# Kernel optimization log

Measured on AMD Instinct MI355X. Metric: run time of the kernel, lower is better.

Reference implementation:

```python
"""Hybrid bidirectional encoder trunk (DEPTH post-norm DeepNorm layers) applied with the same
weights to two request groups.

Inputs : x_prompt (BATCH, SEQ, D_MODEL), x_sample (DEC_BATCH, DEC_SEQ, D_MODEL), per-layer weights
         stacked along a leading DEPTH axis.
Outputs: (y_prompt (BATCH, SEQ, D_MODEL), y_sample (DEC_BATCH, DEC_SEQ, D_MODEL)).

Each layer:
  h   = x @ W_in                       single combined projection, columns split among head groups
  A   = 2-D neighbourhood attention    (4 heads, window min(8,ROWS) x 16, clamped, learned 2-D rel. bias)
  B   = grouped-query attention        (8 q heads / 2 kv heads, RMS-normed q,k, 2-D axial rotary)
  C   = chunked spatial gating (gMLP)  (4 channel groups, u * (W_s LN(v) + b) over 128-token chunks)
  x   = LN1(alpha * x + concat(A,B,C) @ W_out)
  x   = LN2(alpha * x + ExpertChoiceSwiGLU(x))
"""
import jax, jax.numpy as jnp
from jax import lax
import numpy as np

D_MODEL = 1024
BATCH = 4
SEQ = 4096
DEPTH = 4
DEC_BATCH = 16
DEC_SEQ = 4096

GRID_W = 64
HEAD_DIM = D_MODEL // 16
NA_HEADS = 4
NA_KH_MAX = 8
NA_KW = 16
GQA_HEADS = 8
GQA_KV_HEADS = 2
Q_BLOCK = 128
ROPE_THETA = 10000.0
SG_GROUPS = 4
SG_CHUNK = 128
NA_WIDTH = NA_HEADS * HEAD_DIM
GQA_WIDTH = GQA_HEADS * HEAD_DIM
KV_WIDTH = GQA_KV_HEADS * HEAD_DIM
SG_WIDTH = SG_GROUPS * HEAD_DIM
D_MIX = NA_WIDTH + GQA_WIDTH + SG_WIDTH
D_IN = 3 * NA_WIDTH + GQA_WIDTH + 2 * KV_WIDTH + 2 * SG_WIDTH
N_EXPERTS = 16
CAPACITY_FACTOR = 2
D_EXPERT = 2048
LN_EPS = 1e-5
QK_EPS = 1e-6
DN_ALPHA = (2 * DEPTH) ** 0.25
DN_BETA = (8 * DEPTH) ** -0.25


def layer_norm(x, g, b):
    xf = x.astype(jnp.float32)
    mu = jnp.mean(xf, -1, keepdims=True)
    var = jnp.mean(jnp.square(xf - mu), -1, keepdims=True)
    return ((xf - mu) * lax.rsqrt(var + LN_EPS) * g + b).astype(x.dtype)


def rms_norm(x, g):
    xf = x.astype(jnp.float32)
    return (xf * lax.rsqrt(jnp.mean(xf * xf, -1, keepdims=True) + QK_EPS) * g).astype(x.dtype)


def axial_rope_angles(S):
    t = jnp.arange(S)
    row = (t // GRID_W).astype(jnp.float32)
    col = (t % GRID_W).astype(jnp.float32)
    n_freq = HEAD_DIM // 4
    inv = ROPE_THETA ** (-jnp.arange(n_freq, dtype=jnp.float32) / n_freq)
    ang = jnp.concatenate([row[:, None] * inv, col[:, None] * inv], -1)
    return jnp.cos(ang), jnp.sin(ang)


def apply_rope(x, cos, sin):
    xf = x.astype(jnp.float32).reshape(*x.shape[:-1], HEAD_DIM // 2, 2)
    x0, x1 = xf[..., 0], xf[..., 1]
    c = cos[None, :, None, :]
    s = sin[None, :, None, :]
    out = jnp.stack([x0 * c - x1 * s, x0 * s + x1 * c], -1)
    return out.reshape(x.shape).astype(x.dtype)


def neighbourhood_attention(q, k, v, rpb):
    B, S, H, dh = q.shape
    rows = S // GRID_W
    kh = min(NA_KH_MAX, rows)
    qg = q.reshape(B, rows, GRID_W, H, dh)
    kg = k.reshape(B, rows, GRID_W, H, dh)
    vg = v.reshape(B, rows, GRID_W, H, dh)
    col = jnp.arange(GRID_W)
    col_start = jnp.clip(col - NA_KW // 2, 0, GRID_W - NA_KW)
    col_idx = col_start[:, None] + jnp.arange(NA_KW)[None, :]
    dcol = col_idx - col[:, None] + (NA_KW - 1)
    scale = HEAD_DIM ** -0.5

    def row_block(r):
        rs = jnp.clip(r - kh // 2, 0, rows - kh)
        qr = lax.dynamic_index_in_dim(qg, r, axis=1, keepdims=False)
        kb = lax.dynamic_slice_in_dim(kg, rs, kh, axis=1)
        vb = lax.dynamic_slice_in_dim(vg, rs, kh, axis=1)
        kn = kb[:, :, col_idx]
        vn = vb[:, :, col_idx]
        drow = rs + jnp.arange(kh) - r + (NA_KH_MAX - 1)
        bias = rpb[:, drow][:, :, dcol].transpose(0, 2, 1, 3)
        s = jnp.einsum('bwhd,biwjhd->bhwij', qr, kn,
                       preferred_element_type=jnp.float32) * scale + bias[None].astype(jnp.float32)
        p = jax.nn.softmax(s.reshape(B, H, GRID_W, kh * NA_KW), axis=-1)
        p = p.reshape(B, H, GRID_W, kh, NA_KW).astype(vn.dtype)
        return jnp.einsum('bhwij,biwjhd->bwhd', p, vn)

    o = lax.map(row_block, jnp.arange(rows))
    return jnp.moveaxis(o, 0, 1).reshape(B, S, H, dh)


def gqa_attention(q, k, v):
    B, S, H, dh = q.shape
    G = H // GQA_KV_HEADS
    nb = S // Q_BLOCK
    scale = HEAD_DIM ** -0.5
    qb = q.reshape(B, nb, Q_BLOCK, GQA_KV_HEADS, G, dh).transpose(1, 0, 2, 3, 4, 5)

    def block(qi):
        s = jnp.einsum('bqkgd,bskd->bkgqs', qi, k, preferred_element_type=jnp.float32) * scale
        p = jax.nn.softmax(s, axis=-1).astype(v.dtype)
        return jnp.einsum('bkgqs,bskd->bqkgd', p, v)

    o = lax.map(block, qb)
    return o.transpose(1, 0, 2, 3, 4, 5).reshape(B, S, H, dh)


def spatial_gating(u, v, w_s, b_s, g_v, b_v):
    B, S, G, c = v.shape
    vn = layer_norm(v, g_v, b_v)
    nc = S // SG_CHUNK
    vc = vn.reshape(B, nc, SG_CHUNK, G, c)
    mixed = jnp.einsum('gpq,bnqgc->bnpgc', w_s, vc) + b_s.T[None, None, :, :, None]
    return u * mixed.reshape(B, S, G, c)


def token_mixer(x, w_in, rpb, q_norm, k_norm, w_s, b_s, g_v, b_v, w_out, cos, sin):
    B, S, _ = x.shape
    h = x @ w_in
    sizes = (NA_WIDTH, NA_WIDTH, NA_WIDTH, GQA_WIDTH, KV_WIDTH, KV_WIDTH, SG_WIDTH, SG_WIDTH)
    points = [int(p) for p in np.cumsum(sizes)[:-1]]
    qa, ka, va, qb, kb, vb, uc, vc = jnp.split(h, points, axis=-1)

    def heads(t, n):
        return t.reshape(B, S, n, HEAD_DIM)

    ya = neighbourhood_attention(heads(qa, NA_HEADS), heads(ka, NA_HEADS), heads(va, NA_HEADS), rpb)
    qb = apply_rope(rms_norm(heads(qb, GQA_HEADS), q_norm), cos, sin)
    kb = apply_rope(rms_norm(heads(kb, GQA_KV_HEADS), k_norm), cos, sin)
    yb = gqa_attention(qb, kb, heads(vb, GQA_KV_HEADS))
    yc = spatial_gating(jax.nn.gelu(heads(uc, SG_GROUPS)), jax.nn.gelu(heads(vc, SG_GROUPS)),
                        w_s, b_s, g_v, b_v)
    y = jnp.concatenate([ya.reshape(B, S, NA_WIDTH), yb.reshape(B, S, GQA_WIDTH),
                         yc.reshape(B, S, SG_WIDTH)], axis=-1)
    return y @ w_out


def expert_choice_ffn(x, w_router, w_gate, w_up, w_down):
    B, S, D = x.shape
    n = B * S
    cap = CAPACITY_FACTOR * n // N_EXPERTS
    xt = x.reshape(n, D)
    aff = jax.nn.softmax((xt @ w_router).astype(jnp.float32), axis=-1)
    gate, idx = lax.top_k(aff.T, cap)
    xe = xt[idx]
    hid = jax.nn.silu(jnp.einsum('ecd,edf->ecf', xe, w_gate)) * jnp.einsum('ecd,edf->ecf', xe, w_up)
    ye = jnp.einsum('ecf,efd->ecd', hid, w_down) * gate[..., None].astype(x.dtype)
    out = jnp.zeros_like(xt).at[idx.reshape(-1)].add(ye.reshape(-1, D))
    return out.reshape(B, S, D)


def run_trunk(x, ln_in_g, ln_in_b, w_in, na_rpb, q_norm, k_norm, sg_w, sg_b, sg_ln_g, sg_ln_b,
              w_out, ln1_g, ln1_b, w_router, w_gate, w_up, w_down, ln2_g, ln2_b):
    S = x.shape[1]
    cos, sin = axial_rope_angles(S)
    x = layer_norm(x, ln_in_g, ln_in_b)
    for l in range(DEPTH):
        mix = token_mixer(x, w_in[l], na_rpb[l], q_norm[l], k_norm[l], sg_w[l], sg_b[l],
                          sg_ln_g[l], sg_ln_b[l], w_out[l], cos, sin)
        x = layer_norm(DN_ALPHA * x + mix, ln1_g[l], ln1_b[l])
        ffn = expert_choice_ffn(x, w_router[l], w_gate[l], w_up[l], w_down[l])
        x = layer_norm(DN_ALPHA * x + ffn, ln2_g[l], ln2_b[l])
    return x


def setup_inputs(seed: int = 0) -> dict:
    key = jax.random.key(seed)
    ks = jax.random.split(key, 21)
    f32 = jnp.float32

    def nrm(k, shape, scale):
        return jax.random.normal(k, shape, f32) * scale

    def gain(k, shape):
        return 1.0 + 0.02 * jax.random.normal(k, shape, f32)

    return {
        "x_prompt": nrm(ks[0], (BATCH, SEQ, D_MODEL), 1.0),
        "x_sample": nrm(ks[1], (DEC_BATCH, DEC_SEQ, D_MODEL), 1.0),
        "ln_in_g": gain(ks[2], (D_MODEL,)),
        "ln_in_b": nrm(ks[3], (D_MODEL,), 0.02),
        "w_in": nrm(ks[4], (DEPTH, D_MODEL, D_IN), D_MODEL ** -0.5),
        "na_rpb": nrm(ks[5], (DEPTH, NA_HEADS, 2 * NA_KH_MAX - 1, 2 * NA_KW - 1), 0.1),
        "q_norm": gain(ks[6], (DEPTH, HEAD_DIM)),
        "k_norm": gain(ks[7], (DEPTH, HEAD_DIM)),
        "sg_w": nrm(ks[8], (DEPTH, SG_GROUPS, SG_CHUNK, SG_CHUNK), SG_CHUNK ** -0.5),
        "sg_b": gain(ks[9], (DEPTH, SG_GROUPS, SG_CHUNK)),
        "sg_ln_g": gain(ks[10], (DEPTH, SG_GROUPS, HEAD_DIM)),
        "sg_ln_b": nrm(ks[11], (DEPTH, SG_GROUPS, HEAD_DIM), 0.02),
        "w_out": nrm(ks[12], (DEPTH, D_MIX, D_MODEL), DN_BETA * D_MIX ** -0.5),
        "ln1_g": gain(ks[13], (DEPTH, D_MODEL)),
        "ln1_b": nrm(ks[14], (DEPTH, D_MODEL), 0.02),
        "w_router": nrm(ks[15], (DEPTH, D_MODEL, N_EXPERTS), D_MODEL ** -0.5),
        "w_gate": nrm(ks[16], (DEPTH, N_EXPERTS, D_MODEL, D_EXPERT), D_MODEL ** -0.5),
        "w_up": nrm(ks[17], (DEPTH, N_EXPERTS, D_MODEL, D_EXPERT), D_MODEL ** -0.5),
        "w_down": nrm(ks[18], (DEPTH, N_EXPERTS, D_EXPERT, D_MODEL), DN_BETA * D_EXPERT ** -0.5),
        "ln2_g": gain(ks[19], (DEPTH, D_MODEL)),
        "ln2_b": nrm(ks[20], (DEPTH, D_MODEL), 0.02),
    }


def reference(x_prompt, x_sample, ln_in_g, ln_in_b, w_in, na_rpb, q_norm, k_norm, sg_w, sg_b,
              sg_ln_g, sg_ln_b, w_out, ln1_g, ln1_b, w_router, w_gate, w_up, w_down, ln2_g, ln2_b):
    y_prompt = run_trunk(x_prompt, ln_in_g, ln_in_b, w_in, na_rpb, q_norm, k_norm, sg_w, sg_b,
                         sg_ln_g, sg_ln_b, w_out, ln1_g, ln1_b, w_router, w_gate, w_up, w_down,
                         ln2_g, ln2_b)
    y_sample = run_trunk(x_sample, ln_in_g, ln_in_b, w_in, na_rpb, q_norm, k_norm, sg_w, sg_b,
                         sg_ln_g, sg_ln_b, w_out, ln1_g, ln1_b, w_router, w_gate, w_up, w_down,
                         ln2_g, ln2_b)
    return (y_prompt, y_sample)
```

## Files before the change

### kernel.hip

```cpp
#include <hip/hip_runtime.h>
#include <hip/hip_bf16.h>
#include <cstdio>
#include <cstdint>
#ifndef BAL_PROBE
#define BAL_PROBE 0
#endif
#ifndef BAL_PROBE_N
#define BAL_PROBE_N 0
#endif
#ifndef LN1_ROWS
#define LN1_ROWS 4
#endif
#ifndef GQA_MSUM
#define GQA_MSUM false
#endif
namespace pg8 {
#define PG8_LAS __attribute__((address_space(3)))
typedef unsigned short bf16_t;
typedef short bf16x8 __attribute__((ext_vector_type(8)));
typedef float f32x4 __attribute__((ext_vector_type(4)));
typedef unsigned u32x4 __attribute__((ext_vector_type(4)));
typedef int v4i_t __attribute__((ext_vector_type(4)));
typedef int v8i_t __attribute__((ext_vector_type(8)));
constexpr int BM = 256, BK = 64, HALF = 128, HTB = HALF * BK * 2  , STAGE_BYTES = 8 * HTB, NXCD = 8, WGM = 8;
// ... 487 lines not shown
      for(int d0=0;d0<2;++d0)stg[orow*64+d0*32+r32]=__float2bfloat16(o[d0][r]*rli[r]);}
    asm volatile("s_waitcnt lgkmcnt(0)":::"memory");
    #pragma unroll
    for(int i=0;i<4;++i){const int row=i*8+(lane>>3),ch=lane&7; const u32x4 v=*(const u32x4*)(stg+row*64+ch*8); ATTN_STORE16(Ow+(long)row*OP+ch*8,v);} }
  asm volatile("s_waitcnt lgkmcnt(0)\n\ts_barrier":::"memory");
  #undef DMA_K
  #undef DMA_V
  #undef CMASK
  #undef START
  #undef RESC
  #undef ROT
}
constexpr int ATTN_LDS_BYTES=LDS_BYTES;
#undef SBAR
#undef WAIT_BAR
}

typedef unsigned short bf16;
typedef float f32x16 __attribute__((ext_vector_type(16)));
typedef short s16x4 __attribute__((ext_vector_type(4)));
typedef short v4i16_t __attribute__((ext_vector_type(4)));
typedef unsigned u32x2 __attribute__((ext_vector_type(2)));
typedef float f32x2v __attribute__((ext_vector_type(2)));
using pg8::bf16x8; using pg8::u32x4;

constexpr int DM = 1024, SEQ = 4096, T_P = 4 * 4096, T_S = 16 * 4096, TT = T_P + T_S, NBATCH = 20;
constexpr int DIN = 2048, NLAYER = 4, NEXP = 16, DEXP = 2048;
constexpr int CAP_P = T_P / 8, CAP_S = T_S / 8, ROWS_P = NEXP * CAP_P, ROWS_E = 2 * TT;
constexpr float LN_EPS = 1e-5f, QK_EPS = 1e-6f;
constexpr float DN_ALPHA = 1.6817928305074290861f;
constexpr float LOG2E = 1.4426950408889634f;
constexpr float C2 = 0.125f * LOG2E;
constexpr int H_NAQ = 0, H_NAK = 256, H_NAV = 512, H_GQ = 768, H_GK = 1280, H_GV = 1408, H_UC = 1536, H_VC = 1792;
constexpr int Y_NA = 0, Y_GQA = 256, Y_SG = 768;

constexpr size_t MiB = 1u << 20;
constexpr size_t WS_CTL = 0, CTL_ZERO_BYTES = 1 * MiB;
constexpr size_t WS_ROPE = 1 * MiB;
constexpr size_t WS_WSBF = 2 * MiB;
constexpr size_t WS_WIN = 4 * MiB;
constexpr size_t WS_WOUT = 8 * MiB;
constexpr size_t WS_WGU = 16 * MiB;
constexpr size_t WS_WD = 144 * MiB;
constexpr size_t WS_AFF = 208 * MiB;
constexpr size_t WS_SLOTOF = 214 * MiB;
constexpr size_t WS_IDX = 220 * MiB;
constexpr size_t WS_GATE = 221 * MiB;
constexpr size_t WS_STATS = 222 * MiB;
constexpr size_t WS_XB = 224 * MiB;
constexpr size_t WS_H = 384 * MiB;
constexpr size_t WS_HID = 704 * MiB;
constexpr size_t WS_XB8 = 1344 * MiB;
constexpr size_t WS_VT = 1424 * MiB;
constexpr size_t WS_DUMMY = 1468 * MiB;
constexpr size_t WS_END = 1468 * MiB;
constexpr int VTP = SEQ + 64;
constexpr int CW_TMO = 0, CW_BAR = 4096;

constexpr int NWAVES = 8;
constexpr int RING_BYTES = 131072, LDSCTL_OFF = RING_BYTES, MISC_OFF = LDSCTL_OFF + 320, LDS_BYTES = 147456;

__device__ __forceinline__ unsigned f2bf(float f) { unsigned u = __builtin_bit_cast(unsigned, f); return (u + 0x7fffu + ((u >> 16) & 1u)) >> 16; }
__device__ __forceinline__ unsigned pk2(float lo, float hi) { return f2bf(lo) | (f2bf(hi) << 16); }
__device__ __forceinline__ float bf2f(unsigned short b) { return __builtin_bit_cast(float, (unsigned)b << 16); }
template <int O> __device__ __forceinline__ float shx(float v) {
    static_assert(O >= 1 && O < 32, "ds_swizzle bit mode covers xor distances 1..31");
    return __builtin_bit_cast(float, __builtin_amdgcn_ds_swizzle(__builtin_bit_cast(int, v), 0x1f | (O << 10)));
}
__device__ __forceinline__ float sum32(float v) { const auto rr = __builtin_amdgcn_permlane32_swap(__float_as_uint(v), __float_as_uint(v), false, false); return __uint_as_float(rr[0]) + __uint_as_float(rr[1]); }
__device__ __forceinline__ float max32(float v) { const auto rr = __builtin_amdgcn_permlane32_swap(__float_as_uint(v), __float_as_uint(v), false, false); return fmaxf(__uint_as_float(rr[0]), __uint_as_float(rr[1])); }
__device__ __forceinline__ float other32(float v, bool upper) { const auto rr = __builtin_amdgcn_permlane32_swap(__float_as_uint(v), __float_as_uint(v), false, false); return __uint_as_float(upper ? rr[0] : rr[1]); }
__device__ __forceinline__ float wave_sum(float v) {
    v += shx<1>(v); v += shx<2>(v); v += shx<4>(v); v += shx<8>(v); v += shx<16>(v);
    return sum32(v);
}
__device__ __forceinline__ float gelu_tanh(float x) {
    const float u = 0.7978845608028654f * (x + 0.044715f * x * x * x);
    const float e = __builtin_amdgcn_exp2f((2.0f * LOG2E) * u);
    const float th = 1.0f - 2.0f * __builtin_amdgcn_rcpf(e + 1.0f);
    return 0.5f * x * (1.0f + th);
}
__device__ __forceinline__ float clamp8(float v) { return __builtin_amdgcn_fmed3f(v, -440.f, 440.f); }
__device__ __forceinline__ unsigned pk4_fp8(float a, float b, float c, float d) { int w = 0; w = __builtin_amdgcn_cvt_pk_fp8_f32(clamp8(a), clamp8(b), w, false); w = __builtin_amdgcn_cvt_pk_fp8_f32(clamp8(c), clamp8(d), w, true); return (unsigned)w; }
constexpr float WGU_SCALE = 64.f, WD_SCALE = 128.f, HID_SCALE = 8.f, YE_SCALE = 64.f;
__device__ __forceinline__ int crow(int r, int hi) { return (r & 3) + 8 * (r >> 2) + 4 * hi; }
__device__ __forceinline__ s16x4 tr_read(const LAS unsigned char* p) { return __builtin_bit_cast(s16x4, __builtin_amdgcn_ds_read_tr16_b64_v4i16((LAS v4i16_t*)p)); }
#define MFMA32(a, b, c) __builtin_amdgcn_mfma_f32_32x32x16_bf16((a), (b), (c), 0, 0, 0)

using pg8::Unit; using pg8::BM; using pg8::HALF;
__device__ __forceinline__ u32x4 pack8(const f32x4& a, const f32x4& b) { u32x4 w; w.x = pg8::cvt_pk_bf16(a[0], a[1]); w.y = pg8::cvt_pk_bf16(a[2], a[3]); w.z = pg8::cvt_pk_bf16(b[0], b[1]); w.w = pg8::cvt_pk_bf16(b[2], b[3]); return w; }

struct EpiIn {
    static constexpr bool PERM = true, AFTER_DRAIN = false;
    bf16* H; const float* qn; const float* kn; const float* gv; const float* bv; const float* rope; bf16* VT;
    __device__ __forceinline__ void operator()(const f32x4 (&acc)[2][2][4][2], const Unit& u, int wr, int wc, int fr, int fq) const {
        const int pn = u.pn;
        int mode; const float* gain = qn; float osc = 1.f;
        if (pn == 0) { mode = 1; osc = C2; } else if (pn <= 2) mode = 0; else if (pn <= 4) { mode = 2; gain = qn; osc = C2; }
        else if (pn == 5) { if (wc < 2) { mode = 2; gain = kn; osc = 1.f; } else mode = 0; } else if (pn == 6) mode = 3; else mode = 4;
        const int row0 = u.pm * BM + wr * 64 + fr;
        bf16* Hb = H + (size_t)row0 * DIN + pn * 256 + wc * 64 + 8 * fq;
#define EPI_ROWS(BODY) _Pragma("unroll") for (int ai = 0; ai < 2; ++ai) _Pragma("unroll") for (int m = 0; m < 4; ++m) { const int rofs = ai * HALF + m * 16; f32x4 v[2][2]; \
            _Pragma("unroll") for (int bj = 0; bj < 2; ++bj) _Pragma("unroll") for (int n = 0; n < 2; ++n) v[bj][n] = acc[ai][bj][m][n]; \
            BODY \
            bf16* rowp = Hb + (size_t)rofs * DIN; _Pragma("unroll") for (int bj = 0; bj < 2; ++bj) *(u32x4*)(rowp + 32 * bj) = pack8(v[bj][0], v[bj][1]); }
#define EPI_ALL(EXPR) _Pragma("unroll") for (int bj = 0; bj < 2; ++bj) _Pragma("unroll") for (int n = 0; n < 2; ++n) { EXPR }
        if (mode == 5) {
#pragma unroll
// ... 76 lines not shown
                    for (int i = 0; i < 4; ++i) o[n][i] = g[i] * __builtin_amdgcn_rcpf(1.0f + __builtin_amdgcn_exp2f(-LOG2E * g[i])) * up[i]; }
                u32x2 w; w.x = pk4_fp8(o[0][0], o[0][1], o[0][2], o[0][3]); w.y = pk4_fp8(o[1][0], o[1][1], o[1][2], o[1][3]);
                *(u32x2*)(HID + (size_t)(row0 + ai * HALF + m * 16) * DEXP + col0) = w; }
    }
};
struct EpiDown {
    static constexpr bool PERM = true, AFTER_DRAIN = false;
    unsigned char* YE; const float* gate;
    __device__ __forceinline__ void operator()(const f32x4 (&acc)[2][2][4][2], const Unit& u, int wr, int wc, int fr, int fq) const {
        const int row0 = u.pm * BM + wr * 64 + fr, col0 = u.pn * BM + wc * 32 + 8 * fq;
#pragma unroll
        for (int ai = 0; ai < 2; ++ai)
#pragma unroll
            for (int m = 0; m < 4; ++m) { const int row = row0 + ai * HALF + m * 16; const float gt = gate[row] * (YE_SCALE / (WD_SCALE * HID_SCALE));
#pragma unroll
                for (int bj = 0; bj < 2; ++bj) { const f32x4 a = acc[ai][bj][m][0] * gt, c = acc[ai][bj][m][1] * gt; u32x2 w; w.x = pk4_fp8(a[0], a[1], a[2], a[3]); w.y = pk4_fp8(c[0], c[1], c[2], c[3]);
                    *(u32x2*)(YE + (size_t)row * DM + col0 + bj * HALF) = w; } }
    }
};

struct Frame {
    LAS unsigned char* lds;
    int tid, lane, wave, vcu, G, gw, NGW;
};

__device__ __forceinline__ void transpose_item(const float* W, int N, int K, bf16* dst_row0, LAS float* scr, int k0, int n0, int lane) {
    float tv[32];
#pragma unroll
    for (int i = 0; i < 32; ++i) tv[i] = __builtin_nontemporal_load(W + (size_t)(k0 + 2 * i + (lane >> 5)) * N + n0 + (lane & 31));
#pragma unroll
    for (int i = 0; i < 32; ++i) scr[(2 * i + (lane >> 5)) * 33 + (lane & 31)] = tv[i];
    asm volatile("s_waitcnt lgkmcnt(0)" ::: "memory");
    const int c = lane & 7;
#pragma unroll
    for (int j = 0; j < 4; ++j) { const int n = (lane >> 3) + 8 * j; const LAS float* s = scr + (8 * c) * 33 + n;
        u32x4 o; o.x = pk2(s[0 * 33], s[1 * 33]); o.y = pk2(s[2 * 33], s[3 * 33]); o.z = pk2(s[4 * 33], s[5 * 33]); o.w = pk2(s[6 * 33], s[7 * 33]);
        *(u32x4*)(dst_row0 + (size_t)n * K + k0 + 8 * c) = o; }
    asm volatile("s_waitcnt lgkmcnt(0)" ::: "memory");
}
__device__ __forceinline__ void transpose_item_fp8(const float* W, int N, int K, unsigned char* dst_row0, LAS float* scr, int k0, int n0, int lane, float sc) {
    float tv[32];
#pragma unroll
    for (int i = 0; i < 32; ++i) tv[i] = __builtin_nontemporal_load(W + (size_t)(k0 + 2 * i + (lane >> 5)) * N + n0 + (lane & 31));
#pragma unroll
    for (int i = 0; i < 32; ++i) scr[(2 * i + (lane >> 5)) * 33 + (lane & 31)] = tv[i];
    asm volatile("s_waitcnt lgkmcnt(0)" ::: "memory");
    const int c = lane & 7;
#pragma unroll
    for (int j = 0; j < 4; ++j) { const int n = (lane >> 3) + 8 * j; const LAS float* s = scr + (8 * c) * 33 + n;
        u32x2 o; o.x = pk4_fp8(s[0 * 33] * sc, s[1 * 33] * sc, s[2 * 33] * sc, s[3 * 33] * sc); o.y = pk4_fp8(s[4 * 33] * sc, s[5 * 33] * sc, s[6 * 33] * sc, s[7 * 33] * sc);
        *(u32x2*)(dst_row0 + (size_t)n * K + k0 + 8 * c) = o; }
    asm volatile("s_waitcnt lgkmcnt(0)" ::: "memory");
}
__device__ __forceinline__ void conv_phase(Frame& F, int l, const float* w_in, const float* w_out, const float* w_gate, const float* w_up, const float* w_down, const float* sg_w, unsigned char* ws) {
    LAS float* scr = (LAS float*)(F.lds + F.wave * 16384);
    bf16* WIN = (bf16*)(ws + WS_WIN); bf16* WOUT = (bf16*)(ws + WS_WOUT); unsigned char* WGU = ws + WS_WGU; unsigned char* WD = ws + WS_WD; bf16* WSB = (bf16*)(ws + WS_WSBF);
    constexpr int I_IN = 16 * 64, I_OUT = 16 * 32, I_G = 16 * 1024, I_D = 16 * 1024, NIT = I_IN + I_OUT + 2 * I_G + I_D;
    for (int it = F.gw; it < NIT; it += F.NGW) {
        int r = it;
        if (r < I_IN) { const int kb = r >> 6, nb = r & 63, n0 = 32 * nb; const int pn = n0 >> 8, c = n0 & 255, wc = c >> 6, bj = (c >> 5) & 1;
            transpose_item(w_in + (size_t)l * DM * DIN, DIN, DM, WIN + (size_t)(256 * pn + 128 * bj + 32 * wc) * DM, scr, 64 * kb, n0, F.lane); continue; }
        r -= I_IN;
        if (r < I_OUT) { const int kb = r >> 5, nb = r & 31, n0 = 32 * nb;
            transpose_item(w_out + (size_t)l * DM * DM, DM, DM, WOUT + (size_t)n0 * DM, scr, 64 * kb, n0, F.lane); continue; }
        r -= I_OUT;
        if (r < 2 * I_G) { const int which = r >= I_G; if (which) r -= I_G; const int e = r >> 10, kb = (r >> 6) & 15, nb = r & 63, n0 = 32 * nb;
            const float* W = (which ? w_up : w_gate) + ((size_t)l * NEXP + e) * DM * DEXP;
            transpose_item_fp8(W, DEXP, DM, WGU + ((size_t)e * 4096 + (n0 >> 7) * 256 + which * 128 + (n0 & 127)) * DM, scr, 64 * kb, n0, F.lane, WGU_SCALE); continue; }
        r -= 2 * I_G;
        { const int e = r >> 10, kb = (r >> 5) & 31, nb = r & 31, n0 = 32 * nb;
            transpose_item_fp8(w_down + ((size_t)l * NEXP + e) * DEXP * DM, DM, DEXP, WD + ((size_t)e * DM + n0) * DEXP, scr, 64 * kb, n0, F.lane, WD_SCALE); }
    }
    const float* sw = sg_w + (size_t)l * 4 * 128 * 128;
    for (int i = F.gw * 64 + F.lane; i < 4 * 128 * 128; i += F.NGW * 64) WSB[i] = (bf16)f2bf(sw[i]);
}

__device__ __forceinline__ void row_ln(f32x4 (&v)[4], const float* g, const float* b, int lane) {
    float s = 0.f;
#pragma unroll
    for (int j = 0; j < 4; ++j) s += (v[j][0] + v[j][1]) + (v[j][2] + v[j][3]);
    const float mean = wave_sum(s) * (1.f / DM); float s2 = 0.f;
#pragma unroll
    for (int j = 0; j < 4; ++j) { v[j] = v[j] - mean; s2 += (v[j][0] * v[j][0] + v[j][1] * v[j][1]) + (v[j][2] * v[j][2] + v[j][3] * v[j][3]); }
    const float rstd = 1.f / sqrtf(wave_sum(s2) * (1.f / DM) + LN_EPS);
#pragma unroll
    for (int j = 0; j < 4; ++j) { const f32x4 gg = *(const f32x4*)(g + 4 * lane + 256 * j), bb = *(const f32x4*)(b + 4 * lane + 256 * j); v[j] = v[j] * rstd * gg + bb; }
}
__device__ __forceinline__ void row_ln_stats(f32x4 (&v)[4], const float* g, const float* b, int lane, float& mean_o, float& rstd_o) {
    float s = 0.f;
#pragma unroll
    for (int j = 0; j < 4; ++j) s += (v[j][0] + v[j][1]) + (v[j][2] + v[j][3]);
    const float mean = wave_sum(s) * (1.f / DM); float s2 = 0.f;
#pragma unroll
    for (int j = 0; j < 4; ++j) { v[j] = v[j] - mean; s2 += (v[j][0] * v[j][0] + v[j][1] * v[j][1]) + (v[j][2] * v[j][2] + v[j][3] * v[j][3]); }
    const float rstd = 1.f / sqrtf(wave_sum(s2) * (1.f / DM) + LN_EPS);
#pragma unroll
    for (int j = 0; j < 4; ++j) { const f32x4 gg = *(const f32x4*)(g + 4 * lane + 256 * j), bb = *(const f32x4*)(b + 4 * lane + 256 * j); v[j] = v[j] * rstd * gg + bb; }
    mean_o = mean; rstd_o = rstd;
}
__device__ __forceinline__ void store_row(const f32x4 (&v)[4], float* xrow, bf16* xbrow, int lane) {
#pragma unroll
    for (int j = 0; j < 4; ++j) { *(f32x4*)(xrow + 4 * lane + 256 * j) = v[j]; u32x2 w; w.x = pk2(v[j][0], v[j][1]); w.y = pk2(v[j][2], v[j][3]); *(u32x2*)(xbrow + 4 * lane + 256 * j) = w; }
}

__device__ __forceinline__ void store_row_bf(const f32x4 (&v)[4], bf16* xbrow, int lane) {
#pragma unroll
    for (int j = 0; j < 4; ++j) { u32x2 w; w.x = pk2(v[j][0], v[j][1]); w.y = pk2(v[j][2], v[j][3]); *(u32x2*)(xbrow + 4 * lane + 256 * j) = w; }
}
__device__ __forceinline__ void prologue_phase(Frame& F, const float* xp, const float* xs, const float* g, const float* b, float* X, unsigned char* ws) {
    float* rope = (float*)(ws + WS_ROPE);
    for (int i = F.gw * 64 + F.lane; i < SEQ * 32; i += F.NGW * 64) {
        const int s = i >> 5, p = i & 31, fi = p & 15; const float pos = (float)((p < 16) ? (s >> 6) : (s & 63));
        const float inv = powf(10000.0f, -(float)fi / 16.0f); const float ang = pos * inv;
        rope[2 * i] = cosf(ang); rope[2 * i + 1] = sinf(ang);
    }
    bf16* XB = (bf16*)(ws + WS_XB);
    for (int m = F.gw; m < TT; m += F.NGW) {
        const float* src = (m < T_P) ? xp + (size_t)m * DM : xs + (size_t)(m - T_P) * DM;
        f32x4 v[4];
#pragma unroll
        for (int j = 0; j < 4; ++j) v[j] = *(const f32x4*)(src + 4 * F.lane + 256 * j);
        row_ln(v, g, b, F.lane);
        store_row_bf(v, XB + (size_t)m * DM, F.lane);
    }
}

__device__ __forceinline__ float router_reduce(float (&lg)[16], int lane) {
// ... 257 lines not shown
#pragma unroll
        for (int i = 0; i < 16; ++i) s[i] = 0.f;
#pragma unroll
        for (int d0 = 0; d0 < 4; ++d0) s = MFMA32(kf[d0], qf[d0], s);
        unsigned okm = 0xffffu;
        if (NA) {
            okm = 0u; const int kr = rs + (t >> 1), kh = t & 1, brow = (kr - rr + 7) * 31;
#pragma unroll
            for (int i = 0; i < 16; ++i) { const int kc = 32 * kh + crow(i, h); const bool ok = (kc >= cs) && (kc < cs + 16); const int idx = ok ? brow + kc - qc + 15 : 0;
                const float bia = rpbh[idx]; s[i] = ok ? s[i] + bia : -1e30f; okm |= ok ? (1u << i) : 0u; }
        }
        float mx = s[0];
#pragma unroll
        for (int i = 1; i < 16; ++i) mx = fmaxf(mx, s[i]);
        mx = max32(mx);
        const float mn = fmaxf(m, mx), alpha = __builtin_amdgcn_exp2f(m - mn); m = mn;
        float rsum = 0.f;
#pragma unroll
        for (int i = 0; i < 16; ++i) { float p = __builtin_amdgcn_exp2f(s[i] - mn); if (NA) p = ((okm >> i) & 1u) ? p : 0.f; s[i] = p; rsum += p; }
        l = l * alpha + rsum;
#pragma unroll
        for (int i = 0; i < 4; ++i) *(LAS u32x4*)(vl + vwoff + i * 8 * 144) = vr[i];
        if (h == 0) wsf[r] = alpha;
        asm volatile("s_waitcnt lgkmcnt(0)" ::: "memory");
#pragma unroll
        for (int g4 = 0; g4 < 4; ++g4) { const f32x4 a4 = *(const LAS f32x4*)(wsf + 8 * g4 + 4 * h);
#pragma unroll
            for (int j = 0; j < 4; ++j) { o0[4 * g4 + j] *= a4[j]; o1[4 * g4 + j] *= a4[j]; } }
        u32x4 pw0, pw1;
        pw0.x = pg8::cvt_pk_bf16(s[0], s[1]); pw0.y = pg8::cvt_pk_bf16(s[2], s[3]); pw0.z = pg8::cvt_pk_bf16(s[4], s[5]); pw0.w = pg8::cvt_pk_bf16(s[6], s[7]);
        pw1.x = pg8::cvt_pk_bf16(s[8], s[9]); pw1.y = pg8::cvt_pk_bf16(s[10], s[11]); pw1.z = pg8::cvt_pk_bf16(s[12], s[13]); pw1.w = pg8::cvt_pk_bf16(s[14], s[15]);
        const bf16x8 pa0 = __builtin_bit_cast(bf16x8, pw0), pa1 = __builtin_bit_cast(bf16x8, pw1);
#pragma unroll
        for (int sp = 0; sp < 2; ++sp) {
#pragma unroll
            for (int db = 0; db < 2; ++db) {
                const s16x4 lo = tr_read(vl + troff + (16 * sp) * 144 + 64 * db), hi = tr_read(vl + troff + (16 * sp + 8) * 144 + 64 * db);
                const bf16x8 bfr = __builtin_shufflevector(lo, hi, 0, 1, 2, 3, 4, 5, 6, 7);
                if (db == 0) o0 = MFMA32(sp ? pa1 : pa0, bfr, o0); else o1 = MFMA32(sp ? pa1 : pa0, bfr, o1);
            }
        }
        asm volatile("s_waitcnt lgkmcnt(0)" ::: "memory");
    }
    l = sum32(l);
    if (h == 0) wsf[32 + r] = l;
    asm volatile("s_waitcnt lgkmcnt(0)" ::: "memory");
#pragma unroll
    for (int i = 0; i < 16; ++i) { const int q = crow(i, h); const float rl = 1.0f / wsf[32 + q];
        Ob[(size_t)q * DM + r] = (bf16)f2bf(o0[i] * rl); Ob[(size_t)q * DM + 32 + r] = (bf16)f2bf(o1[i] * rl); }
    asm volatile("s_waitcnt lgkmcnt(0)" ::: "memory");
}

__device__ __forceinline__ void sgu_part(Frame& F, int l, const float* sg_b, unsigned char* ws) {
    const bf16* H = (const bf16*)(ws + WS_H); bf16* Y = (bf16*)(ws + WS_HID); const bf16* WSB = (const bf16*)(ws + WS_WSBF);
    const int lane = F.lane, r = lane & 31, h = lane >> 5;
    LAS unsigned char* vnl = F.lds;
    const int pt = F.wave >> 1, ct = F.wave & 1;
    const int i16 = lane & 15, tq = i16 >> 2, tp = i16 & 3, blk = (lane >> 4) & 1;
    u32x4 stg[2];
    { const int u = F.vcu; if (u < NBATCH * 32 * 4) { const int g = u & 3, ch = (u >> 2) & 31, b = u >> 7; const size_t tok0 = (size_t)b * SEQ + ch * 128;
#pragma unroll
        for (int i = 0; i < 2; ++i) { const int idx = F.tid + 512 * i, row = idx >> 3, chunk = idx & 7; stg[i] = *(const u32x4*)(H + (tok0 + row) * DIN + H_VC + 64 * g + 8 * chunk); } } }
    for (int u = F.vcu; u < NBATCH * 32 * 4; u += F.G) {
        const int g = u & 3, ch = (u >> 2) & 31, b = u >> 7; const size_t tok0 = (size_t)b * SEQ + ch * 128;
#pragma unroll
        for (int i = 0; i < 2; ++i) { const int idx = F.tid + 512 * i, row = idx >> 3, chunk = idx & 7; *(LAS u32x4*)(vnl + row * 144 + chunk * 16) = stg[i]; }
        __syncthreads();
        { const int un = u + F.G; if (un < NBATCH * 32 * 4) { const int gn = un & 3, chn = (un >> 2) & 31, bn = un >> 7; const size_t tokn = (size_t)bn * SEQ + chn * 128;
#pragma unroll
            for (int i = 0; i < 2; ++i) { const int idx = F.tid + 512 * i, row = idx >> 3, chunk = idx & 7; stg[i] = *(const u32x4*)(H + (tokn + row) * DIN + H_VC + 64 * gn + 8 * chunk); } } }
        unsigned short uu[16];
#pragma unroll
        for (int i = 0; i < 16; ++i) uu[i] = H[(tok0 + 32 * pt + crow(i, h)) * DIN + H_UC + 64 * g + 32 * ct + r];
        f32x16 z;
#pragma unroll
        for (int i = 0; i < 16; ++i) z[i] = 0.f;
#pragma unroll
        for (int s = 0; s < 8; ++s) {
            const bf16x8 a = *(const bf16x8*)(WSB + ((size_t)(g * 128 + 32 * pt + r) * 128 + 16 * s + 8 * h));
            const s16x4 lo = tr_read(vnl + (16 * s + 8 * h + tq) * 144 + (32 * ct + 16 * blk + 4 * tp) * 2), hi = tr_read(vnl + (16 * s + 8 * h + 4 + tq) * 144 + (32 * ct + 16 * blk + 4 * tp) * 2);
            z = MFMA32(a, __builtin_shufflevector(lo, hi, 0, 1, 2, 3, 4, 5, 6, 7), z);
        }
        const float* bs = sg_b + ((size_t)l * 4 + g) * 128;
#pragma unroll
        for (int i = 0; i < 16; ++i) { const int pp = 32 * pt + crow(i, h); const size_t tok = tok0 + pp; const int c = 32 * ct + r;
            Y[tok * DM + Y_SG + 64 * g + c] = (bf16)f2bf(bf2f(uu[i]) * (z[i] + bs[pp])); }
        __syncthreads();
    }
}
__device__ __forceinline__ void gqa_part(int vcu, int G, char* lds, unsigned char* ws, const float* qn, const float* kn) {
    const bf16* H = (const bf16*)(ws + WS_H); bf16* Y = (bf16*)(ws + WS_HID);
    float gq = 0.f, gk = 0.f;
    for (int i = 0; i < 64; ++i) { gq = fmaxf(gq, fabsf(qn[i])); gk = fmaxf(gk, fabsf(kn[i])); }
    const bool nomax = (64.0f * C2 * gq * gk) * 1.02f <= 40.0f;
    if (nomax) {
        for (int id = vcu; id < NBATCH * 8 * 16; id += G) {
            const int qb = id & 15, hg = (id >> 4) & 3, kvh = (id >> 6) & 1, b = id >> 7, hq = kvh * 4 + hg;
            const size_t t0 = (size_t)b * SEQ;
            attn_body::attn_unit<8, true, GQA_MSUM>((const attn_body::bf16*)(H + (t0 + 256 * qb) * DIN + H_GQ + 64 * hq), (const attn_body::bf16*)(H + t0 * DIN + H_GK + 64 * kvh),
                                          (const attn_body::bf16*)(H + t0 * DIN + H_GV + 64 * kvh), (attn_body::bf16*)(Y + (t0 + 256 * qb) * DM + Y_GQA + 64 * hq), lds);
        }
    } else {
        for (int id = vcu; id < NBATCH * 8 * 16; id += G) {
            const int qb = id & 15, hg = (id >> 4) & 3, kvh = (id >> 6) & 1, b = id >> 7, hq = kvh * 4 + hg;
            const size_t t0 = (size_t)b * SEQ;
            attn_body::attn_unit<8, false>((const attn_body::bf16*)(H + (t0 + 256 * qb) * DIN + H_GQ + 64 * hq), (const attn_body::bf16*)(H + t0 * DIN + H_GK + 64 * kvh),
                                           (const attn_body::bf16*)(H + t0 * DIN + H_GV + 64 * kvh), (attn_body::bf16*)(Y + (t0 + 256 * qb) * DM + Y_GQA + 64 * hq), lds);
// ... 126 lines not shown
#endif
#ifndef REP0
#define REP0 1
#endif
#ifndef REP2
#define REP2 1
#endif
#ifndef REP4
#define REP4 1
#endif
#ifndef REP9
#define REP9 1
#endif
#ifndef REP1
#define REP1 1
#endif
#ifndef REP2A
#define REP2A 1
#endif
#ifndef REP2B
#define REP2B 1
#endif
#ifndef REP2C
#define REP2C 1
#endif
#ifndef NA_VAR
#define NA_VAR 1
#endif
#ifndef REP3
#define REP3 1
#endif
#ifndef REPP
#define REPP 1
#endif
#ifndef REP5
#define REP5 1
#endif
#ifndef REP6
#define REP6 1
#endif
#ifndef REP7
#define REP7 1
#endif
#ifndef REP8
#define REP8 1
#endif
#define REPEAT(n) _Pragma("nounroll") for (int rep_ = 0; rep_ < (n); ++rep_)
#if MK_FUSED
    for (int l = 0; l < NLAYER; ++l) {
#else
    for (int l = a.l_lo; l < a.l_hi; ++l) {
#endif
        if (IN(0) && (l == 0 || REP0 > 1)) {
            REPEAT(l == 0 ? REP0 : REP0 - 1) { FRAME(); KArgP k = KA(); conv_phase(F, l, k->in[4], k->in[12], k->in[16], k->in[17], k->in[18], k->in[8], k->ws); }
            if (l == 0) REPEAT(REPP) { FRAME(); KArgP k = KA(); prologue_phase(F, k->in[0], k->in[1], k->in[2], k->in[3], k->out, k->ws); }
            SEAM();
        }
        if (IN(1)) REPEAT(REP1) {
            FRAME(); KArgP k = KA(); unsigned char* ws = k->ws;
            pg8::Gemm g{(const bf16*)(ws + WS_XB), (const bf16*)(ws + WS_WIN), TT, DIN, DM, 0};
            pg8::RotOrder S; S.init(TT, DIN, F.G, (int)blockIdx.x);
            EpiIn E{(bf16*)(ws + WS_H), k->in[6] + l * 64, k->in[7] + l * 64, k->in[10] + l * 256, k->in[11] + l * 256, (const float*)(ws + WS_ROPE), (bf16*)(ws + WS_VT)};
            pg8::gemm_phase<EpiIn, pg8::RotOrder, true, true, false, false, false, true>(F.lds, g, S, E);
            SEAM();
        }
        if (IN(2)) REPEAT(REP2) {
            REPEAT(REP2A) { FRAME(); KArgP k = KA(); sgu_part(F, l, k->in[9], k->ws); }
            REPEAT(REP2B) { FRAME(); KArgP k = KA(); gqa_part(F.vcu, F.G, (char*)lds, k->ws, k->in[6] + l * 64, k->in[7] + l * 64); }
            REPEAT(REP2C) { FRAME(); KArgP k = KA(); na_part(F, l, k->in[5], k->ws); }
            SEAM();
        }
        if (IN(3)) {
            REPEAT(REP3 - 1) {
                FRAME(); KArgP k = KA(); unsigned char* ws = k->ws;
                pg8::Gemm g{(const bf16*)(ws + WS_HID), (const bf16*)(ws + WS_WOUT), TT, DM, DM, 0};
                pg8::StaticOrder S; S.init(TT, DM, F.G, (int)blockIdx.x);
                EpiRes E{(const bf16*)(ws + WS_XB), (float*)(ws + WS_DUMMY)};
                pg8::gemm_phase<EpiRes, pg8::StaticOrder, true, true, false, false, false, true>(F.lds, g, S, E);
                SEAM();
            }
            FRAME(); KArgP k = KA(); unsigned char* ws = k->ws;
            pg8::Gemm g{(const bf16*)(ws + WS_HID), (const bf16*)(ws + WS_WOUT), TT, DM, DM, 0};
            pg8::StaticOrder S; S.init(TT, DM, F.G, (int)blockIdx.x);
            EpiRes E{(const bf16*)(ws + WS_XB), k->out};
            pg8::gemm_phase<EpiRes, pg8::StaticOrder, true, true, false, false, false, true>(F.lds, g, S, E);
            SEAM();
        }
        if (IN(4)) { REPEAT(REP4 - 1) { FRAME(); KArgP k = KA(); ln1_router_phase<true>(F, k->out, k->in[13] + l * DM, k->in[14] + l * DM, k->in[15] + (size_t)l * DM * NEXP, k->ws); SEAM(); }
            FRAME(); KArgP k = KA(); ln1_router_phase<false>(F, k->out, k->in[13] + l * DM, k->in[14] + l * DM, k->in[15] + (size_t)l * DM * NEXP, k->ws); SEAM(); }
        if (IN(5)) REPEAT(REP5) { FRAME(); KArgP k = KA(); topk_phase(F, k->ws); SEAM(); }
        if (IN(7)) REPEAT(REP7) {
            FRAME(); KArgP k = KA(); unsigned char* ws = k->ws;
            pg8::Gemm g{(const bf16*)(ws + WS_XB8), (const bf16*)(ws + WS_WGU), ROWS_E, 4096, DM / 2, (size_t)4096 * DM, (const int*)(ws + WS_IDX)};
            pg8::StaticOrder S; S.init(ROWS_E, 4096, F.G, (int)blockIdx.x);
            EpiSwiglu E{ws + WS_HID};
            pg8::gemm_phase<EpiSwiglu, pg8::StaticOrder, true, true, true, true, true, true>(F.lds, g, S, E);
            SEAM();
        }
        if (IN(8)) REPEAT(REP8) {
            FRAME(); KArgP k = KA(); unsigned char* ws = k->ws;
            pg8::Gemm g{(const bf16*)(ws + WS_HID), (const bf16*)(ws + WS_WD), ROWS_E, DM, DEXP / 2, (size_t)DM * DEXP};
            pg8::StaticOrder S; S.init(ROWS_E, DM, F.G, (int)blockIdx.x);
            EpiDown E{ws + WS_H, (const float*)(ws + WS_GATE)};
            pg8::gemm_phase<EpiDown, pg8::StaticOrder, true, true, true, true, false, true>(F.lds, g, S, E);
            SEAM();
        }
#if BAL_PROBE_N
        if (IN(8)) REPEAT(BAL_PROBE_N) {
            FRAME(); KArgP k = KA(); unsigned char* ws = k->ws;
            pg8::Gemm g{(const bf16*)(ws + WS_HID), (const bf16*)(ws + WS_WD), ROWS_E, DM, DEXP / 2, (size_t)DM * DEXP};
            pg8::StaticOrder S; S.init(ROWS_E, DM, F.G, (int)blockIdx.x);
            EpiDown E{ws + WS_DUMMY, (const float*)(ws + WS_GATE)};
            pg8::gemm_phase<EpiDown, pg8::StaticOrder, true, true, true, true, false, (BAL_PROBE != 0)>(F.lds, g, S, E);
            SEAM();
        }
#endif
        if (IN(9)) { REPEAT(REP9 - 1) { FRAME(); KArgP k = KA(); combine_phase<true>(F, k->out, k->in[13] + l * DM, k->in[14] + l * DM, k->in[19] + l * DM, k->in[20] + l * DM, k->ws, l + 1 == NLAYER); SEAM(); }
            FRAME(); KArgP k = KA(); combine_phase<false>(F, k->out, k->in[13] + l * DM, k->in[14] + l * DM, k->in[19] + l * DM, k->in[20] + l * DM, k->ws, l + 1 == NLAYER);
            if (l + 1 < NLAYER) { FRAME(); KArgP k = KA(); conv_phase(F, l + 1, k->in[4], k->in[12], k->in[16], k->in[17], k->in[18], k->in[8], k->ws); }
            SEAM(); }
    }
#undef IN
#undef SEAM
}

extern "C" void kernel_launch(void* const* d_in, const int* in_sizes, int n_in, void* d_out, int out_size, void* d_ws, size_t ws_size, hipStream_t stream) {
    static int grid = 0;
    if (grid == 0) {
        if (n_in != 21 || out_size != TT * DM || ws_size < WS_END) { fprintf(stderr, "kernel_launch: unexpected shapes (n_in %d, out %d, ws %zu)\n", n_in, out_size, ws_size); grid = -1; return; }
        int dev = 0, cus = 0, per_cu = 0;
        if (hipGetDevice(&dev) != hipSuccess || hipDeviceGetAttribute(&cus, hipDeviceAttributeMultiprocessorCount, dev) != hipSuccess) { grid = -1; return; }
        if (hipFuncSetAttribute((const void*)enc_fwd, hipFuncAttributeMaxDynamicSharedMemorySize, LDS_BYTES) != hipSuccess) { fprintf(stderr, "kernel_launch: hipFuncSetAttribute failed\n"); grid = -1; return; }
        if (hipOccupancyMaxActiveBlocksPerMultiprocessor(&per_cu, (const void*)enc_fwd, NWAVES * 64, LDS_BYTES) != hipSuccess || per_cu < 1) fprintf(stderr, "kernel_launch: occupancy query reports %d\n", per_cu);
        (void)hipGetLastError();
        grid = cus;
    }
    if (grid < 0) return;
    if (hipMemsetAsync((char*)d_ws + WS_CTL, 0, CTL_ZERO_BYTES, stream) != hipSuccess) return;
    Args a{};
    for (int i = 0; i < 21; ++i) a.in[i] = (const float*)d_in[i];
    a.out = (float*)d_out; a.ws = (unsigned char*)d_ws; a.pad = 0;
#if MK_FUSED
    a.l_lo = 0; a.l_hi = NLAYER; a.ph_lo = 0; a.ph_hi = NPH; a.use_bar = 1;
    hipLaunchKernelGGL(enc_fwd, dim3(grid), dim3(NWAVES * 64), LDS_BYTES, stream, a);
#else
    a.use_bar = 0;
    for (int l = 0; l < NLAYER; ++l)
        for (int ph = 0; ph < NPH; ++ph) { a.l_lo = l; a.l_hi = l + 1; a.ph_lo = ph; a.ph_hi = ph + 1; hipLaunchKernelGGL(enc_fwd, dim3(grid), dim3(NWAVES * 64), LDS_BYTES, stream, a); }
#endif
}
```

Measured before the change: 11.49 ms.

## Double-buffer converted weights and overlap next-layer conversion with top-k phase

Adds a second workspace set for converted per-layer weights, alternating by layer parity, so the next layer's weight transpose/quantisation can start before the current layer's MoE GEMMs finish. Blocks 32 and above convert the first CONV_SPLIT_ITEMS items during the top-k phase. The remaining items plus the spatial-gating weights are converted after combine as before. This hides part of the conversion cost behind the lightly loaded top-k phase. The cost is about 208 MiB more workspace and extra memory traffic competing with top-k.

```diff
diff --git a/kernel.hip b/kernel.hip
--- a/kernel.hip
+++ b/kernel.hip
@@ -563,8 +563,13 @@
 constexpr size_t WS_HID = 704 * MiB;
 constexpr size_t WS_XB8 = 1344 * MiB;
 constexpr size_t WS_VT = 1424 * MiB;
-constexpr size_t WS_DUMMY = 1468 * MiB;
-constexpr size_t WS_END = 1468 * MiB;
+constexpr size_t WS_SET1 = 1468 * MiB;
+constexpr size_t WS_DUMMY = 1676 * MiB;
+constexpr size_t WS_END = 1676 * MiB;
+__device__ __forceinline__ size_t wset(int l) { return (l & 1) ? (WS_SET1 - 2 * MiB) : (size_t)0; }
+#ifndef CONV_SPLIT_ITEMS
+#define CONV_SPLIT_ITEMS 20480
+#endif
 constexpr int VTP = SEQ + 64;
 constexpr int CW_TMO = 0, CW_BAR = 4096;
 
@@ -747,11 +752,13 @@
         *(u32x2*)(dst_row0 + (size_t)n * K + k0 + 8 * c) = o; }
     asm volatile("s_waitcnt lgkmcnt(0)" ::: "memory");
 }
-__device__ __forceinline__ void conv_phase(Frame& F, int l, const float* w_in, const float* w_out, const float* w_gate, const float* w_up, const float* w_down, const float* sg_w, unsigned char* ws) {
+__device__ __forceinline__ void conv_phase(Frame& F, int l, const float* w_in, const float* w_out, const float* w_gate, const float* w_up, const float* w_down, const float* sg_w, unsigned char* ws0, int it_lo, int it_hi, int vgw, int vngw, bool tail) {
+    unsigned char* ws = ws0 + wset(l);
     LAS float* scr = (LAS float*)(F.lds + F.wave * 16384);
     bf16* WIN = (bf16*)(ws + WS_WIN); bf16* WOUT = (bf16*)(ws + WS_WOUT); unsigned char* WGU = ws + WS_WGU; unsigned char* WD = ws + WS_WD; bf16* WSB = (bf16*)(ws + WS_WSBF);
     constexpr int I_IN = 16 * 64, I_OUT = 16 * 32, I_G = 16 * 1024, I_D = 16 * 1024, NIT = I_IN + I_OUT + 2 * I_G + I_D;
-    for (int it = F.gw; it < NIT; it += F.NGW) {
+    if (it_hi > NIT) it_hi = NIT;
+    for (int it = it_lo + vgw; it < it_hi; it += vngw) {
         int r = it;
         if (r < I_IN) { const int kb = r >> 6, nb = r & 63, n0 = 32 * nb; const int pn = n0 >> 8, c = n0 & 255, wc = c >> 6, bj = (c >> 5) & 1;
             transpose_item(w_in + (size_t)l * DM * DIN, DIN, DM, WIN + (size_t)(256 * pn + 128 * bj + 32 * wc) * DM, scr, 64 * kb, n0, F.lane); continue; }
@@ -766,8 +773,8 @@
         { const int e = r >> 10, kb = (r >> 5) & 31, nb = r & 31, n0 = 32 * nb;
             transpose_item_fp8(w_down + ((size_t)l * NEXP + e) * DEXP * DM, DM, DEXP, WD + ((size_t)e * DM + n0) * DEXP, scr, 64 * kb, n0, F.lane, WD_SCALE); }
     }
-    const float* sw = sg_w + (size_t)l * 4 * 128 * 128;
-    for (int i = F.gw * 64 + F.lane; i < 4 * 128 * 128; i += F.NGW * 64) WSB[i] = (bf16)f2bf(sw[i]);
+    if (tail) { const float* sw = sg_w + (size_t)l * 4 * 128 * 128;
+        for (int i = vgw * 64 + F.lane; i < 4 * 128 * 128; i += vngw * 64) WSB[i] = (bf16)f2bf(sw[i]); }
 }
 
 __device__ __forceinline__ void row_ln(f32x4 (&v)[4], const float* g, const float* b, int lane) {
@@ -1131,7 +1138,7 @@
 }
 
 __device__ __forceinline__ void sgu_part(Frame& F, int l, const float* sg_b, unsigned char* ws) {
-    const bf16* H = (const bf16*)(ws + WS_H); bf16* Y = (bf16*)(ws + WS_HID); const bf16* WSB = (const bf16*)(ws + WS_WSBF);
+    const bf16* H = (const bf16*)(ws + WS_H); bf16* Y = (bf16*)(ws + WS_HID); const bf16* WSB = (const bf16*)(ws + wset(l) + WS_WSBF);
     const int lane = F.lane, r = lane & 31, h = lane >> 5;
     LAS unsigned char* vnl = F.lds;
     const int pt = F.wave >> 1, ct = F.wave & 1;
@@ -1364,13 +1371,13 @@
     for (int l = a.l_lo; l < a.l_hi; ++l) {
 #endif
         if (IN(0) && (l == 0 || REP0 > 1)) {
-            REPEAT(l == 0 ? REP0 : REP0 - 1) { FRAME(); KArgP k = KA(); conv_phase(F, l, k->in[4], k->in[12], k->in[16], k->in[17], k->in[18], k->in[8], k->ws); }
+            REPEAT(l == 0 ? REP0 : REP0 - 1) { FRAME(); KArgP k = KA(); conv_phase(F, l, k->in[4], k->in[12], k->in[16], k->in[17], k->in[18], k->in[8], k->ws, 0, 1 << 30, F.gw, F.NGW, true); }
             if (l == 0) REPEAT(REPP) { FRAME(); KArgP k = KA(); prologue_phase(F, k->in[0], k->in[1], k->in[2], k->in[3], k->out, k->ws); }
             SEAM();
         }
         if (IN(1)) REPEAT(REP1) {
             FRAME(); KArgP k = KA(); unsigned char* ws = k->ws;
-            pg8::Gemm g{(const bf16*)(ws + WS_XB), (const bf16*)(ws + WS_WIN), TT, DIN, DM, 0};
+            pg8::Gemm g{(const bf16*)(ws + WS_XB), (const bf16*)(ws + wset(l) + WS_WIN), TT, DIN, DM, 0};
             pg8::RotOrder S; S.init(TT, DIN, F.G, (int)blockIdx.x);
             EpiIn E{(bf16*)(ws + WS_H), k->in[6] + l * 64, k->in[7] + l * 64, k->in[10] + l * 256, k->in[11] + l * 256, (const float*)(ws + WS_ROPE), (bf16*)(ws + WS_VT)};
             pg8::gemm_phase<EpiIn, pg8::RotOrder, true, true, false, false, false, true>(F.lds, g, S, E);
@@ -1385,14 +1392,14 @@
         if (IN(3)) {
             REPEAT(REP3 - 1) {
                 FRAME(); KArgP k = KA(); unsigned char* ws = k->ws;
-                pg8::Gemm g{(const bf16*)(ws + WS_HID), (const bf16*)(ws + WS_WOUT), TT, DM, DM, 0};
+                pg8::Gemm g{(const bf16*)(ws + WS_HID), (const bf16*)(ws + wset(l) + WS_WOUT), TT, DM, DM, 0};
                 pg8::StaticOrder S; S.init(TT, DM, F.G, (int)blockIdx.x);
                 EpiRes E{(const bf16*)(ws + WS_XB), (float*)(ws + WS_DUMMY)};
                 pg8::gemm_phase<EpiRes, pg8::StaticOrder, true, true, false, false, false, true>(F.lds, g, S, E);
                 SEAM();
             }
             FRAME(); KArgP k = KA(); unsigned char* ws = k->ws;
-            pg8::Gemm g{(const bf16*)(ws + WS_HID), (const bf16*)(ws + WS_WOUT), TT, DM, DM, 0};
+            pg8::Gemm g{(const bf16*)(ws + WS_HID), (const bf16*)(ws + wset(l) + WS_WOUT), TT, DM, DM, 0};
             pg8::StaticOrder S; S.init(TT, DM, F.G, (int)blockIdx.x);
             EpiRes E{(const bf16*)(ws + WS_XB), k->out};
             pg8::gemm_phase<EpiRes, pg8::StaticOrder, true, true, false, false, false, true>(F.lds, g, S, E);
@@ -1400,10 +1407,12 @@
         }
         if (IN(4)) { REPEAT(REP4 - 1) { FRAME(); KArgP k = KA(); ln1_router_phase<true>(F, k->out, k->in[13] + l * DM, k->in[14] + l * DM, k->in[15] + (size_t)l * DM * NEXP, k->ws); SEAM(); }
             FRAME(); KArgP k = KA(); ln1_router_phase<false>(F, k->out, k->in[13] + l * DM, k->in[14] + l * DM, k->in[15] + (size_t)l * DM * NEXP, k->ws); SEAM(); }
-        if (IN(5)) REPEAT(REP5) { FRAME(); KArgP k = KA(); topk_phase(F, k->ws); SEAM(); }
+        if (IN(5)) REPEAT(REP5) { FRAME(); KArgP k = KA(); topk_phase(F, k->ws);
+            if (l + 1 < NLAYER && blockIdx.x >= 32) { FRAME(); KArgP k2 = KA(); conv_phase(F, l + 1, k2->in[4], k2->in[12], k2->in[16], k2->in[17], k2->in[18], k2->in[8], k2->ws, 0, CONV_SPLIT_ITEMS, (blockIdx.x - 32) * NWAVES + F.wave, (gridDim.x - 32) * NWAVES, false); }
+            SEAM(); }
         if (IN(7)) REPEAT(REP7) {
             FRAME(); KArgP k = KA(); unsigned char* ws = k->ws;
-            pg8::Gemm g{(const bf16*)(ws + WS_XB8), (const bf16*)(ws + WS_WGU), ROWS_E, 4096, DM / 2, (size_t)4096 * DM, (const int*)(ws + WS_IDX)};
+            pg8::Gemm g{(const bf16*)(ws + WS_XB8), (const bf16*)(ws + wset(l) + WS_WGU), ROWS_E, 4096, DM / 2, (size_t)4096 * DM, (const int*)(ws + WS_IDX)};
             pg8::StaticOrder S; S.init(ROWS_E, 4096, F.G, (int)blockIdx.x);
             EpiSwiglu E{ws + WS_HID};
             pg8::gemm_phase<EpiSwiglu, pg8::StaticOrder, true, true, true, true, true, true>(F.lds, g, S, E);
@@ -1411,7 +1420,7 @@
         }
         if (IN(8)) REPEAT(REP8) {
             FRAME(); KArgP k = KA(); unsigned char* ws = k->ws;
-            pg8::Gemm g{(const bf16*)(ws + WS_HID), (const bf16*)(ws + WS_WD), ROWS_E, DM, DEXP / 2, (size_t)DM * DEXP};
+            pg8::Gemm g{(const bf16*)(ws + WS_HID), (const bf16*)(ws + wset(l) + WS_WD), ROWS_E, DM, DEXP / 2, (size_t)DM * DEXP};
             pg8::StaticOrder S; S.init(ROWS_E, DM, F.G, (int)blockIdx.x);
             EpiDown E{ws + WS_H, (const float*)(ws + WS_GATE)};
             pg8::gemm_phase<EpiDown, pg8::StaticOrder, true, true, true, true, false, true>(F.lds, g, S, E);
@@ -1420,7 +1429,7 @@
 #if BAL_PROBE_N
         if (IN(8)) REPEAT(BAL_PROBE_N) {
             FRAME(); KArgP k = KA(); unsigned char* ws = k->ws;
-            pg8::Gemm g{(const bf16*)(ws + WS_HID), (const bf16*)(ws + WS_WD), ROWS_E, DM, DEXP / 2, (size_t)DM * DEXP};
+            pg8::Gemm g{(const bf16*)(ws + WS_HID), (const bf16*)(ws + wset(l) + WS_WD), ROWS_E, DM, DEXP / 2, (size_t)DM * DEXP};
             pg8::StaticOrder S; S.init(ROWS_E, DM, F.G, (int)blockIdx.x);
             EpiDown E{ws + WS_DUMMY, (const float*)(ws + WS_GATE)};
             pg8::gemm_phase<EpiDown, pg8::StaticOrder, true, true, true, true, false, (BAL_PROBE != 0)>(F.lds, g, S, E);
@@ -1429,7 +1438,7 @@
 #endif
         if (IN(9)) { REPEAT(REP9 - 1) { FRAME(); KArgP k = KA(); combine_phase<true>(F, k->out, k->in[13] + l * DM, k->in[14] + l * DM, k->in[19] + l * DM, k->in[20] + l * DM, k->ws, l + 1 == NLAYER); SEAM(); }
             FRAME(); KArgP k = KA(); combine_phase<false>(F, k->out, k->in[13] + l * DM, k->in[14] + l * DM, k->in[19] + l * DM, k->in[20] + l * DM, k->ws, l + 1 == NLAYER);
-            if (l + 1 < NLAYER) { FRAME(); KArgP k = KA(); conv_phase(F, l + 1, k->in[4], k->in[12], k->in[16], k->in[17], k->in[18], k->in[8], k->ws); }
+            if (l + 1 < NLAYER) { FRAME(); KArgP k = KA(); conv_phase(F, l + 1, k->in[4], k->in[12], k->in[16], k->in[17], k->in[18], k->in[8], k->ws, CONV_SPLIT_ITEMS, 1 << 30, F.gw, F.NGW, true); }
             SEAM(); }
     }
 #undef IN
```

Measured after the change: 11.43 ms. No clear change (-0.5%).
